# Performance work log

Hardware: AMD Instinct MI355X
Metric: run time of the kernel (lower is better)

The kernel has to match this reference:

```python
import jax, jax.numpy as jnp
from jax import lax
import numpy as np

D_MODEL = 1024
BATCH = 4
SEQ = 4096
DEPTH = 1

NSA_HEADS = 16
NSA_KV_GROUPS = 2
NSA_HEADS_PER_GROUP = NSA_HEADS // NSA_KV_GROUPS
NSA_HEAD_DIM = 64
CMP_BLOCK = 32
CMP_STRIDE = 16
CMP_HIDDEN = 256
SLC_BLOCK = 64
SLC_TOPN = 16
WINDOW = 512
Q_BLOCK = 128
ROPE_THETA = 500000.0
ROPE_DIM = NSA_HEAD_DIM // 4
FORCED_SCORE = 1.0e4

RET_HEADS = 8
RET_KEY_DIM = 64
RET_VAL_DIM = 128
RET_CHUNK = 128
RET_ROPE_THETA = 10000.0

D_FF = 2816
EPS = 1e-6
GN_EPS = 1e-5
NEG_INF = -1e30

NSA_Q_W = NSA_HEADS * NSA_HEAD_DIM
NSA_KV_W = NSA_KV_GROUPS * NSA_HEAD_DIM
NSA_GATE_W = 3 * NSA_HEADS
RET_QK_W = RET_HEADS * RET_KEY_DIM
RET_V_W = RET_HEADS * RET_VAL_DIM
IN_WIDTHS = (NSA_Q_W, NSA_KV_W, NSA_KV_W, NSA_KV_W, NSA_KV_W, NSA_KV_W, NSA_KV_W,
             NSA_GATE_W, RET_QK_W, RET_QK_W, RET_V_W, RET_V_W, 2 * D_MODEL)
D_IN = sum(IN_WIDTHS)


def _rmsnorm(x, g):
    xf = x.astype(jnp.float32)
    y = xf * lax.rsqrt(jnp.mean(xf * xf, axis=-1, keepdims=True) + EPS)
    return (y * g.astype(jnp.float32)).astype(x.dtype)


def _swiglu(x, w_gate, w_up, w_down):
    return (jax.nn.silu(x @ w_gate) * (x @ w_up)) @ w_down


def _rope(x, pos, rot_dim, theta):
    half = rot_dim // 2
    freqs = theta ** (-(jnp.arange(half, dtype=jnp.float32) * 2.0 / rot_dim))
    ang = pos.astype(jnp.float32)[:, None] * freqs[None, :]
    cos = jnp.cos(ang).astype(x.dtype)
    sin = jnp.sin(ang).astype(x.dtype)
    x1 = x[..., :half]
    x2 = x[..., half:rot_dim]
    return jnp.concatenate([x1 * cos - x2 * sin, x2 * cos + x1 * sin, x[..., rot_dim:]], axis=-1)


def _masked_softmax(s, mask):
    s = jnp.where(mask, s.astype(jnp.float32), NEG_INF)
    m = jnp.max(s, axis=-1, keepdims=True)
    p = jnp.where(mask, jnp.exp(s - m), 0.0)
    return p / jnp.maximum(jnp.sum(p, axis=-1, keepdims=True), 1e-20)


def _nsa(q, k_cmp, v_cmp, k_slc, v_slc, k_win, v_win, gates, pos_emb, ck_w1, ck_w2, cv_w1, cv_w2):
    B, G, Hg, S, dh = q.shape
    scale = dh ** -0.5
    pos = jnp.arange(S)
    q = _rope(q, pos, ROPE_DIM, ROPE_THETA)
    k_slc = _rope(k_slc, pos, ROPE_DIM, ROPE_THETA)
    k_win = _rope(k_win, pos, ROPE_DIM, ROPE_THETA)

    n_cmp = (S - CMP_BLOCK) // CMP_STRIDE + 1
    cmp_start = jnp.arange(n_cmp) * CMP_STRIDE
    cmp_end = cmp_start + CMP_BLOCK - 1
    cmp_idx = cmp_start[:, None] + jnp.arange(CMP_BLOCK)[None, :]

    def compress(tok, w1, w2):
        blk = tok[:, :, cmp_idx] + pos_emb
        blk = blk.reshape(B, G, n_cmp, CMP_BLOCK * dh)
        return jax.nn.gelu(blk @ w1) @ w2

    kc = _rope(compress(k_cmp, ck_w1, ck_w2), cmp_end, ROPE_DIM, ROPE_THETA)
    vc = compress(v_cmp, cv_w1, cv_w2)

    n_slc = S // SLC_BLOCK
    s_start = jnp.arange(n_slc) * SLC_BLOCK
    overlap = jnp.clip(jnp.minimum(cmp_start[:, None] + CMP_BLOCK, s_start[None, :] + SLC_BLOCK)
                       - jnp.maximum(cmp_start[:, None], s_start[None, :]), 0, None)
    cmp_to_slc = overlap.astype(jnp.float32) / CMP_BLOCK
    top_n = min(SLC_TOPN, n_slc)

    k_blocks = k_slc.reshape(B, G, n_slc, SLC_BLOCK, dh)
    v_blocks = v_slc.reshape(B, G, n_slc, SLC_BLOCK, dh)
    k_pad = jnp.pad(k_win, ((0, 0), (0, 0), (WINDOW, 0), (0, 0)))
    v_pad = jnp.pad(v_win, ((0, 0), (0, 0), (WINDOW, 0), (0, 0)))
    b_ix = jnp.arange(B)[:, None, None, None]
    g_ix = jnp.arange(G)[None, :, None, None]
    sb = jnp.arange(n_slc)

    def one_block(c):
        q0 = c * Q_BLOCK
        qc = lax.dynamic_slice_in_dim(q, q0, Q_BLOCK, axis=3)
        gc = lax.dynamic_slice_in_dim(gates, q0, Q_BLOCK, axis=3)
        t = q0 + jnp.arange(Q_BLOCK)

        s_c = jnp.einsum('bghqd,bgnd->bghqn', qc, kc) * scale
        p_c = _masked_softmax(s_c, cmp_end[None, :] <= t[:, None])
        o_c = jnp.einsum('bghqn,bgnd->bghqd', p_c.astype(vc.dtype), vc)

        imp = jnp.einsum('bghqn,ns->bgqs', p_c, cmp_to_slc)
        cur = t // SLC_BLOCK
        forced = (sb[None, :] == 0) | (sb[None, :] == cur[:, None]) | (sb[None, :] == cur[:, None] - 1)
        future = sb[None, :] > cur[:, None]
        imp = jnp.where(forced, FORCED_SCORE, jnp.where(future, -FORCED_SCORE, imp))
        _, sel = lax.top_k(imp, top_n)
        k_sel = k_blocks[b_ix, g_ix, sel]
        v_sel = v_blocks[b_ix, g_ix, sel]
        kpos = sel[..., None] * SLC_BLOCK + jnp.arange(SLC_BLOCK)
        s_s = jnp.einsum('bghqd,bgqnkd->bghqnk', qc, k_sel) * scale
        s_s = s_s.reshape(B, G, Hg, Q_BLOCK, top_n * SLC_BLOCK)
        mask_s = (kpos <= t[:, None, None]).reshape(B, G, 1, Q_BLOCK, top_n * SLC_BLOCK)
        p_s = _masked_softmax(s_s, mask_s).reshape(B, G, Hg, Q_BLOCK, top_n, SLC_BLOCK)
        o_s = jnp.einsum('bghqnk,bgqnkd->bghqd', p_s.astype(v_sel.dtype), v_sel)

        kw = lax.dynamic_slice_in_dim(k_pad, q0, WINDOW + Q_BLOCK, axis=2)
        vw = lax.dynamic_slice_in_dim(v_pad, q0, WINDOW + Q_BLOCK, axis=2)
        wpos = q0 - WINDOW + jnp.arange(WINDOW + Q_BLOCK)
        dist = t[:, None] - wpos[None, :]
        mask_w = (wpos[None, :] >= 0) & (dist >= 0) & (dist < WINDOW)
        s_w = jnp.einsum('bghqd,bgkd->bghqk', qc, kw) * scale
        p_w = _masked_softmax(s_w, mask_w)
        o_w = jnp.einsum('bghqk,bgkd->bghqd', p_w.astype(vw.dtype), vw)

        return gc[..., 0:1] * o_c + gc[..., 1:2] * o_s + gc[..., 2:3] * o_w

    out = lax.map(one_block, jnp.arange(S // Q_BLOCK))
    return out.transpose(1, 0, 4, 2, 3, 5).reshape(B, S, G * Hg * dh)


def _retention(q, k, v, gn_gain):
    B, H, S, dk = q.shape
    dv = v.shape[-1]
    C = RET_CHUNK
    N = S // C
    dt = q.dtype
    pos = jnp.arange(S)
    q = _rope(q, pos, dk, RET_ROPE_THETA) * (dk ** -0.5)
    k = _rope(k, pos, dk, RET_ROPE_THETA)
    log_g = jnp.log(1.0 - 2.0 ** (-5.0 - jnp.arange(H, dtype=jnp.float32)))
    i = jnp.arange(C, dtype=jnp.float32)
    diff = i[:, None] - i[None, :]
    decay = jnp.where(diff >= 0, jnp.exp(jnp.maximum(diff, 0.0) * log_g[:, None, None]), 0.0)
    zeta = jnp.exp((C - 1.0 - i)[None, :] * log_g[:, None])
    xi = jnp.exp((i + 1.0)[None, :] * log_g[:, None])
    g_chunk = jnp.exp(C * log_g)

    qc = q.reshape(B, H, N, C, dk)
    kc = k.reshape(B, H, N, C, dk)
    vc = v.reshape(B, H, N, C, dv)
    inner = jnp.einsum('bhncd,bhnkd->bhnck', qc, kc) * decay[None, :, None].astype(dt)
    o_inner = jnp.einsum('bhnck,bhnke->bhnce', inner, vc)
    kv = jnp.einsum('bhncd,bhnce->nbhde', kc * zeta[None, :, None, :, None].astype(dt), vc)
    kv = kv.astype(jnp.float32)

    def step(R, kv_n):
        return g_chunk[None, :, None, None] * R + kv_n, R

    _, R_prev = lax.scan(step, jnp.zeros((B, H, dk, dv), jnp.float32), kv)
    o_cross = jnp.einsum('bhncd,nbhde->bhnce',
                         (qc * xi[None, :, None, :, None].astype(dt)).astype(jnp.float32), R_prev)
    o = (o_inner.astype(jnp.float32) + o_cross).reshape(B, H, S, dv)
    mu = jnp.mean(o, axis=-1, keepdims=True)
    var = jnp.mean(jnp.square(o - mu), axis=-1, keepdims=True)
    on = (o - mu) * lax.rsqrt(var + GN_EPS) * gn_gain.astype(jnp.float32)[None, :, None, :]
    return on.astype(dt).transpose(0, 2, 1, 3).reshape(B, S, H * dv)


def setup_inputs(seed: int = 0) -> dict:
    key = jax.random.key(seed)
    ks = jax.random.split(key, 24)
    f32 = jnp.float32

    def w(k, shape, fan_in):
        return jax.random.normal(k, shape, f32) * (fan_in ** -0.5)

    def gain(k, shape):
        return 1.0 + 0.02 * jax.random.normal(k, shape, f32)

    L = DEPTH
    return {
        "x": jax.random.normal(ks[0], (BATCH, SEQ, D_MODEL), f32),
        "ffn1_norm": gain(ks[1], (L, D_MODEL)),
        "ffn1_w_gate": w(ks[2], (L, D_MODEL, D_FF), D_MODEL),
        "ffn1_w_up": w(ks[3], (L, D_MODEL, D_FF), D_MODEL),
        "ffn1_w_down": w(ks[4], (L, D_FF, D_MODEL), D_FF),
        "mix_norm": gain(ks[5], (L, D_MODEL)),
        "w_in": w(ks[6], (L, D_MODEL, D_IN), D_MODEL),
        "cmp_pos_emb": 0.1 * jax.random.normal(ks[7], (L, CMP_BLOCK, NSA_HEAD_DIM), f32),
        "cmp_k_w1": w(ks[8], (L, CMP_BLOCK * NSA_HEAD_DIM, CMP_HIDDEN), CMP_BLOCK * NSA_HEAD_DIM),
        "cmp_k_w2": w(ks[9], (L, CMP_HIDDEN, NSA_HEAD_DIM), CMP_HIDDEN),
        "cmp_v_w1": w(ks[10], (L, CMP_BLOCK * NSA_HEAD_DIM, CMP_HIDDEN), CMP_BLOCK * NSA_HEAD_DIM),
        "cmp_v_w2": w(ks[11], (L, CMP_HIDDEN, NSA_HEAD_DIM), CMP_HIDDEN),
        "ret_gn_gain": gain(ks[12], (L, RET_HEADS, RET_VAL_DIM)),
        "w_branch_nsa": w(ks[13], (L, NSA_Q_W, D_MODEL), NSA_Q_W),
        "w_branch_ret": w(ks[14], (L, RET_V_W, D_MODEL), RET_V_W),
        "w_out": w(ks[15], (L, D_MODEL, D_MODEL), D_MODEL),
        "ffn2_norm": gain(ks[16], (L, D_MODEL)),
        "ffn2_w_gate": w(ks[17], (L, D_MODEL, D_FF), D_MODEL),
        "ffn2_w_up": w(ks[18], (L, D_MODEL, D_FF), D_MODEL),
        "ffn2_w_down": w(ks[19], (L, D_FF, D_MODEL), D_FF),
        "final_norm": gain(ks[20], (D_MODEL,)),
    }


def reference(x, ffn1_norm, ffn1_w_gate, ffn1_w_up, ffn1_w_down, mix_norm, w_in,
              cmp_pos_emb, cmp_k_w1, cmp_k_w2, cmp_v_w1, cmp_v_w2, ret_gn_gain,
              w_branch_nsa, w_branch_ret, w_out, ffn2_norm, ffn2_w_gate, ffn2_w_up,
              ffn2_w_down, final_norm):
    B, S, _ = x.shape
    G, Hg, dh = NSA_KV_GROUPS, NSA_HEADS_PER_GROUP, NSA_HEAD_DIM
    split_points = [int(p) for p in np.cumsum(IN_WIDTHS)[:-1]]

    def nsa_heads(t):
        return t.reshape(B, S, G, Hg, dh).transpose(0, 2, 3, 1, 4)

    def nsa_kv(t):
        return t.reshape(B, S, G, dh).transpose(0, 2, 1, 3)

    def ret_heads(t, d):
        return t.reshape(B, S, RET_HEADS, d).transpose(0, 2, 1, 3)

    for layer in range(DEPTH):
        h = _rmsnorm(x, ffn1_norm[layer])
        x = x + 0.5 * _swiglu(h, ffn1_w_gate[layer], ffn1_w_up[layer], ffn1_w_down[layer])

        h = _rmsnorm(x, mix_norm[layer])
        proj = h @ w_in[layer]
        (q_a, kc_a, vc_a, ks_a, vs_a, kw_a, vw_a, g_a,
         q_r, k_r, v_r, g_r, g_merge) = jnp.split(proj, split_points, axis=-1)

        nsa_gates = jax.nn.sigmoid(g_a.reshape(B, S, G, Hg, 3).transpose(0, 2, 3, 1, 4))
        a_out = _nsa(nsa_heads(q_a), nsa_kv(kc_a), nsa_kv(vc_a), nsa_kv(ks_a), nsa_kv(vs_a),
                     nsa_kv(kw_a), nsa_kv(vw_a), nsa_gates, cmp_pos_emb[layer],
                     cmp_k_w1[layer], cmp_k_w2[layer], cmp_v_w1[layer], cmp_v_w2[layer])
# ... rest of the reference not shown
```

## Files before the change

### kernel.hip

```cpp
#include <hip/hip_runtime.h>
#include <hip/hip_cooperative_groups.h>
#include <cstdio>
#include <cstdint>
namespace cg = cooperative_groups;

#define LAS __attribute__((address_space(3)))
#define DI __device__ __forceinline__
typedef unsigned short bf16_t;
typedef short bf16x8 __attribute__((ext_vector_type(8)));
typedef short s16x4 __attribute__((ext_vector_type(4)));
typedef float f32x4 __attribute__((ext_vector_type(4)));
typedef float f32x16 __attribute__((ext_vector_type(16)));
typedef unsigned u32x4 __attribute__((ext_vector_type(4)));
typedef unsigned u32x2 __attribute__((ext_vector_type(2)));

constexpr int T = 16384, SEQ = 4096, DM = 1024, FF = 2816, DIN = 6960;
constexpr float EPS = 1e-6f, GN_EPS = 1e-5f;
constexpr float C2 = 0.125f * 1.4426950408889634f;

constexpr size_t MiB = 1u << 20, KiB = 1u << 10;
constexpr size_t WS_SS1 = 0, WS_SS2 = 64 * KiB, WS_SS3 = 128 * KiB, WS_CBIAS = 192 * KiB;
constexpr size_t WS_BAR = 208 * KiB;
constexpr size_t WS_COSN = 256 * KiB, WS_SINN = 384 * KiB, WS_COSR = 512 * KiB, WS_SINR = 1024 * KiB;
constexpr size_t WS_KC = 1536 * KiB, WS_VC = 1792 * KiB;
constexpr size_t WS_BPART = 2 * MiB + 128 * KiB;
constexpr size_t WS_W2K = 2 * MiB, WS_W2V = 2 * MiB + 32 * KiB, WS_W1K = 3 * MiB, WS_W1V = 4 * MiB;
constexpr size_t WS_WGU1 = 5 * MiB, WS_WD1 = 16 * MiB, WS_RP = 5 * MiB;
constexpr size_t WS_WIN = 22 * MiB, WS_WGM = 32 * MiB, WS_WN = 36 * MiB, WS_WR = 38 * MiB, WS_WO = 40 * MiB;
constexpr size_t WS_WGU2 = 42 * MiB, WS_WD2 = 53 * MiB;
constexpr size_t WS_XB = 59 * MiB;
constexpr size_t WS_QA = 91 * MiB, WS_KV = 123 * MiB, WS_QKR = 155 * MiB, WS_VR = 187 * MiB, WS_GR = 219 * MiB, WS_END = 251 * MiB;
constexpr size_t WS_ACT = WS_QA, WS_GATEA = WS_QKR, WS_GATER = WS_GR, WS_MIX = WS_KV;

constexpr int LDS_BYTES = 147456;

DI unsigned f2bf(float f) { unsigned u = __builtin_bit_cast(unsigned, f); return (u + 0x7fffu + ((u >> 16) & 1u)) >> 16; }
typedef float f32x2_t __attribute__((ext_vector_type(2))); typedef __bf16 bf16x2_t __attribute__((ext_vector_type(2)));
DI unsigned pk2(float lo, float hi) { f32x2_t v = {lo, hi}; bf16x2_t b = __builtin_convertvector(v, bf16x2_t); return __builtin_bit_cast(unsigned, b); }
DI float bf2f(unsigned short h) { return __builtin_bit_cast(float, (unsigned)h << 16); }
DI float bflo(unsigned w) { return __builtin_bit_cast(float, w << 16); }
DI float bfhi(unsigned w) { return __builtin_bit_cast(float, w & 0xffff0000u); }
DI int crow(int r, int hi) { return (r & 3) + 8 * (r >> 2) + 4 * hi; }
DI float wave_sum(float v) {
#pragma unroll
    for (int o = 1; o < 64; o <<= 1) v += __shfl_xor(v, o);
    return v;
}
DI float xhalf(float v) {
    unsigned w = __builtin_bit_cast(unsigned, v); asm volatile("" : "+v"(w));
    const auto rr = __builtin_amdgcn_permlane32_swap(__builtin_bit_cast(unsigned, v), w, false, false);
    return __builtin_bit_cast(float, (threadIdx.x & 32) ? rr[0] : rr[1]);
}
DI bf16x8 pack8(const f32x16& x, int s) {
    u32x4 p; p.x = pk2(x[8 * s], x[8 * s + 1]); p.y = pk2(x[8 * s + 2], x[8 * s + 3]); p.z = pk2(x[8 * s + 4], x[8 * s + 5]); p.w = pk2(x[8 * s + 6], x[8 * s + 7]);
    return __builtin_bit_cast(bf16x8, p);
}
#define MFMA32(a, b, c) __builtin_amdgcn_mfma_f32_32x32x16_bf16((a), (b), (c), 0, 0, 0)
typedef short v4i16_t __attribute__((ext_vector_type(4)));
DI s16x4 vtr(const LAS char* p) { return __builtin_bit_cast(s16x4, __builtin_amdgcn_ds_read_tr16_b64_v4i16((LAS v4i16_t*)p)); }
DI bf16x8 cat8(s16x4 lo, s16x4 hi) { return (bf16x8){lo[0], lo[1], lo[2], lo[3], hi[0], hi[1], hi[2], hi[3]}; }
DI float sigmoidf_(float x) { return __builtin_amdgcn_rcpf(1.f + __expf(-x)); }
DI float xsum(float v) { return v + xhalf(v); }
DI float xmax(float v) { return fmaxf(v, xhalf(v)); }
DI int ldim(int p) { return p < 8 ? p : (p < 32 ? p + 8 : (p < 40 ? p - 24 : p)); }

namespace pg8 {
constexpr int BM = 256, BK = 64, HALF = 128, HTB = HALF * BK * 2, STAGE_BYTES = 8 * HTB, NXCD = 8, WGM = 8;
__host__ __device__ __forceinline__ int lds_byte(int r, int c) { const int st = (r >> 4) * 2 + (c >> 5), rr = r & 15, cc = c & 31, ob = rr * 64 + cc * 2; return st * 1024 + (ob ^ (((ob >> 9) & 1) << 5)); }
__host__ __device__ __forceinline__ void stage_rc(int b, int& R, int& C) { const int st = b / 1024, sb = b % 1024, swz = sb ^ (((sb >> 9) & 1) << 5); R = (st >> 1) * 16 + swz / 64; C = (st & 1) * 32 + (swz % 64) / 2; }
__host__ __device__ __forceinline__ int perm32(int rho) { const int n = rho >> 4, i = rho & 15; return 8 * (i >> 2) + 4 * n + (i & 3); }
struct Unit { int pm, pn; };
struct Gemm { const bf16_t* A; const bf16_t* Bt; int lda, K; };
struct StaticOrder {
    int nM, nN, nwg, G, c;
    DI void init(int M, int N, int G_, int c_) { nM = M / BM; nN = N / BM; nwg = nM * nN; G = G_; c = c_; }
    DI bool map(long L, Unit& u) const {
        if (L >= nwg) return false;
        int wgid = (int)L; { const int q = nwg / NXCD, r = nwg % NXCD, xcd = wgid % NXCD, off = wgid / NXCD; wgid = (xcd < r ? xcd * (q + 1) : r * (q + 1) + (xcd - r) * q) + off; }
        const int nig = WGM * nN, gid = wgid / nig, fm = gid * WGM, gsz = (nM - fm) < WGM ? (nM - fm) : WGM;
        u.pm = fm + ((wgid % nig) % gsz); u.pn = (wgid % nig) / gsz; return true;
    }
    DI bool next(int i, Unit& u) const { return map((long)i * G + c, u); }
};
struct GateOrder {
    StaticOrder S;
    DI bool next(int i, Unit& u) const { if (!S.map((long)(i >> 1) * S.G + S.c, u)) return false; u.pn += 4 * (i & 1); return true; }
};

template <class Epi, class Sched>
__device__ __forceinline__ void gemm_phase(LAS unsigned char* lds, const Gemm g, const Sched& S, const Epi& E) {
    const int tid = threadIdx.x, wid = __builtin_amdgcn_readfirstlane(tid >> 6), lane = tid & 63, wr = wid >> 2, wc = wid & 3, fr = lane & 15, fq = lane >> 4;
    const int K = g.K, nt = K / BK, lda = g.lda;
    unsigned voffA[2], voffB[2];
#pragma unroll
    for (int i = 0; i < 2; ++i) { int R, C; stage_rc(tid * 16 + i * 8192, R, C); const int Rb = (R & ~31) + perm32(R & 31);
        voffA[i] = (unsigned)(R * lda + C) * 2u; voffB[i] = (unsigned)(Rb * K + C) * 2u; }
    const size_t kstep = (size_t)(BK * 2);
    const size_t hstepA = (size_t)HALF * lda * 2, hstepB = (size_t)HALF * K * 2;
    const size_t tstepA = 2 * hstepA, tstepB = 2 * hstepB;
    const unsigned ldsw = (unsigned)wid * 1024u;
    const int aoff = lds_byte(wr * 64 + fr, fq * 8), boff = lds_byte(wc * 32 + fr, fq * 8);
#define PG8_SA(b, h) (((b) * 2 + (h)) * HTB)
#define PG8_SB(b, h) ((4 + (b) * 2 + (h)) * HTB)
#define PG8_STAGE(bufoff, gbase, voff) do { _Pragma("unroll") for (int _i = 0; _i < 2; ++_i) \
        __builtin_amdgcn_global_load_lds((const unsigned*)((const char*)(gbase) + (voff)[_i]), (LAS unsigned*)(lds + (bufoff) + ldsw + _i * 8192), 16, 0, 0); } while (0)
#define PG8_LDA(dst, b, h) do { _Pragma("unroll") for (int m = 0; m < 4; ++m) _Pragma("unroll") for (int k = 0; k < 2; ++k) dst[m][k] = *(const LAS bf16x8*)(lds + PG8_SA(b, h) + aoff + m * 2048 + k * 1024); } while (0)
#define PG8_LDB(dst, b, h) do { _Pragma("unroll") for (int n = 0; n < 2; ++n) _Pragma("unroll") for (int k = 0; k < 2; ++k) dst[n][k] = *(const LAS bf16x8*)(lds + PG8_SB(b, h) + boff + n * 2048 + k * 1024); } while (0)
#define PG8_MMA(ai, bj, At, Bt) do { __builtin_amdgcn_s_setprio(1); _Pragma("unroll") for (int m = 0; m < 4; ++m) _Pragma("unroll") for (int n = 0; n < 2; ++n) _Pragma("unroll") for (int k = 0; k < 2; ++k) \
        acc[ai][bj][m][n] = __builtin_amdgcn_mfma_f32_16x16x32_bf16(Bt[n][k], At[m][k], acc[ai][bj][m][n], 0, 0, 0); __builtin_amdgcn_s_setprio(0); } while (0)
#define PG8_WAIT_V(n) asm volatile("s_waitcnt vmcnt(" #n ")" ::: "memory")
#define PG8_WAIT_L(n) asm volatile("s_waitcnt lgkmcnt(" #n ")" ::: "memory")
#define PG8_BAR __builtin_amdgcn_s_barrier()
#define PG8_SCHED __builtin_amdgcn_sched_barrier(0)
    Unit cur, nxt; int ui = 0;
    if (!S.next(0, cur)) return;
    f32x4 acc[2][2][4][2];
#pragma unroll
    for (int a = 0; a < 2; ++a)
#pragma unroll
        for (int b = 0; b < 2; ++b)
#pragma unroll
            for (int m = 0; m < 4; ++m)
#pragma unroll
                for (int n = 0; n < 2; ++n) acc[a][b][m][n] = (f32x4){0.f, 0.f, 0.f, 0.f};
    bf16x8 At[4][2], B0[2][2], B1[2][2];
    const char* cA = (const char*)g.A + (size_t)cur.pm * tstepA; const char* cB = (const char*)g.Bt + (size_t)cur.pn * tstepB;
    PG8_STAGE(PG8_SB(0, 0), cB, voffB); PG8_STAGE(PG8_SB(0, 1), cB + hstepB, voffB); PG8_STAGE(PG8_SA(0, 0), cA, voffA); PG8_STAGE(PG8_SA(0, 1), cA + hstepA, voffA);
    if (wr == 1) PG8_BAR;
    PG8_WAIT_V(2); PG8_BAR;
    PG8_STAGE(PG8_SB(1, 0), cB + kstep, voffB); PG8_STAGE(PG8_SA(1, 0), cA + kstep, voffA); PG8_STAGE(PG8_SB(1, 1), cB + hstepB + kstep, voffB);
    PG8_WAIT_V(6); PG8_BAR;
    for (;;) {
        const bool has_next = S.next(ui + 1, nxt);
        const char* nA = has_next ? (const char*)g.A + (size_t)nxt.pm * tstepA : cA; const char* nB = has_next ? (const char*)g.Bt + (size_t)nxt.pn * tstepB : cB;
        for (int t = 0; t < nt; t += 2) {
            const bool last = (t == nt - 2);
            const char* a1 = cA + (size_t)(t + 1) * kstep;
            const char* a2 = last ? nA : cA + (size_t)(t + 2) * kstep; const char* b2 = last ? nB : cB + (size_t)(t + 2) * kstep;
            const char* a3 = a2 + kstep; const char* b3 = b2 + kstep;
            PG8_LDB(B0, 0, 0); PG8_LDB(B1, 0, 1); PG8_SCHED; PG8_LDA(At, 0, 0); PG8_STAGE(PG8_SA(1, 1), a1 + hstepA, voffA);
            PG8_WAIT_V(8); PG8_WAIT_L(0); PG8_BAR; PG8_MMA(0, 0, At, B0); PG8_MMA(0, 1, At, B1); PG8_BAR; PG8_SCHED;
            PG8_LDA(At, 0, 1); PG8_STAGE(PG8_SB(0, 0), b2, voffB); PG8_STAGE(PG8_SB(0, 1), b2 + hstepB, voffB); PG8_STAGE(PG8_SA(0, 0), a2, voffA);
            PG8_WAIT_V(8); PG8_WAIT_L(0); PG8_BAR; PG8_MMA(1, 0, At, B0); PG8_MMA(1, 1, At, B1); PG8_BAR; PG8_SCHED;
            PG8_LDB(B0, 1, 0); PG8_LDB(B1, 1, 1); PG8_SCHED; PG8_LDA(At, 1, 0); PG8_STAGE(PG8_SA(0, 1), a2 + hstepA, voffA);
            PG8_WAIT_V(8); PG8_WAIT_L(0); PG8_BAR; PG8_MMA(0, 0, At, B0); PG8_MMA(0, 1, At, B1); PG8_BAR; PG8_SCHED;
            PG8_LDA(At, 1, 1); PG8_STAGE(PG8_SB(1, 0), b3, voffB); PG8_STAGE(PG8_SB(1, 1), b3 + hstepB, voffB); PG8_STAGE(PG8_SA(1, 0), a3, voffA);
            PG8_WAIT_V(8); PG8_WAIT_L(0); PG8_BAR; PG8_MMA(1, 0, At, B0); PG8_MMA(1, 1, At, B1); PG8_BAR; PG8_SCHED;
        }
        if (wr == 0) PG8_BAR;
        E(acc, cur, wr, wc, fr, fq);
        if (!has_next) break;
#pragma unroll
        for (int a = 0; a < 2; ++a)
#pragma unroll
            for (int b = 0; b < 2; ++b)
#pragma unroll
                for (int m = 0; m < 4; ++m)
#pragma unroll
                    for (int n = 0; n < 2; ++n) acc[a][b][m][n] = (f32x4){0.f, 0.f, 0.f, 0.f};
        cur = nxt; cA = nA; cB = nB; ++ui;
        if (wr == 1) PG8_BAR;
    }
    PG8_WAIT_V(0);
    PG8_BAR;
#undef PG8_SA
#undef PG8_SB
#undef PG8_STAGE
#undef PG8_LDA
#undef PG8_LDB
#undef PG8_MMA
#undef PG8_WAIT_V
#undef PG8_WAIT_L
#undef PG8_BAR
#undef PG8_SCHED
}
typedef f32x4 Acc[2][2][4][2];
DI void st16(bf16_t* p, f32x4 a, f32x4 b) { u32x4 w; w.x = pk2(a[0], a[1]); w.y = pk2(a[2], a[3]); w.z = pk2(b[0], b[1]); w.w = pk2(b[2], b[3]); *(u32x4*)p = w; }

struct EpiSwiGLU {
    bf16_t* ACT; const float* ss;
    DI void operator()(const Acc& acc, const Unit& u, int wr, int wc, int fr, int fq) const {
        float ssv[8];
#pragma unroll
        for (int i = 0; i < 8; ++i) ssv[i] = ss[u.pm * BM + (i >> 2) * HALF + wr * 64 + (i & 3) * 16 + fr];
        __builtin_amdgcn_sched_barrier(0);
#pragma unroll
        for (int ai = 0; ai < 2; ++ai)
#pragma unroll
            for (int m = 0; m < 4; ++m) {
                const int row = u.pm * BM + ai * HALF + wr * 64 + m * 16 + fr;
                const float rs = rsqrtf(ssv[ai * 4 + m] * (1.f / DM) + EPS);
                f32x4 o[2];
// ... 11 lines not shown
#pragma unroll
        for (int ai = 0; ai < 2; ++ai) {
            f32x4 xv[4][2][2]; u32x4 xw[4][2];
#pragma unroll
            for (int m = 0; m < 4; ++m)
#pragma unroll
                for (int bj = 0; bj < 2; ++bj) { const size_t off = (size_t)(u.pm * BM + ai * HALF + wr * 64 + m * 16 + fr) * DM + u.pn * BM + bj * HALF + wc * 32 + fq * 8;
                    if (IN16) xw[m][bj] = *(const u32x4*)(xin16 + off);
                    else { xv[m][bj][0] = *(const f32x4*)(xin32 + off); xv[m][bj][1] = *(const f32x4*)(xin32 + off + 4); } }
            __builtin_amdgcn_sched_barrier(0);
#pragma unroll
            for (int m = 0; m < 4; ++m) {
                const int row = u.pm * BM + ai * HALF + wr * 64 + m * 16 + fr;
                float sq = 0.f;
#pragma unroll
                for (int bj = 0; bj < 2; ++bj) {
                    const size_t off = (size_t)row * DM + u.pn * BM + bj * HALF + wc * 32 + fq * 8;
                    f32x4 x0, x1;
                    if (IN16) { const u32x4 w = xw[m][bj]; x0 = (f32x4){bflo(w.x), bfhi(w.x), bflo(w.y), bfhi(w.y)}; x1 = (f32x4){bflo(w.z), bfhi(w.z), bflo(w.w), bfhi(w.w)}; }
                    else { x0 = xv[m][bj][0]; x1 = xv[m][bj][1]; }
                    x0 = x0 + acc[ai][bj][m][0] * scale; x1 = x1 + acc[ai][bj][m][1] * scale;
                    if (OUT32) { *(f32x4*)(xout + off) = x0; *(f32x4*)(xout + off + 4) = x1; }
                    if (OUT16) st16(xb + off, x0, x1);
                    if (SS) sq += (x0[0] * x0[0] + x0[1] * x0[1]) + (x0[2] * x0[2] + x0[3] * x0[3]) + (x1[0] * x1[0] + x1[1] * x1[1]) + (x1[2] * x1[2] + x1[3] * x1[3]);
                }
                if (SS) { sq += __shfl_xor(sq, 16); sq += __shfl_xor(sq, 32); if (fq == 0) atomicAdd(ss + row, sq); }
            }
        }
    }
};
struct EpiProj {
    bf16_t *QA, *KV, *QKR, *VR, *GR; const float* ss; const float *cosN, *sinN, *cosR, *sinR;
    DI void operator()(const Acc& acc, const Unit& u, int wr, int wc, int fr, int fq) const {
        const int t = u.pn;
        float ssv[8];
#pragma unroll
        for (int i = 0; i < 8; ++i) ssv[i] = ss[u.pm * BM + (i >> 2) * HALF + wr * 64 + (i & 3) * 16 + fr];
        __builtin_amdgcn_sched_barrier(0);
#pragma unroll
        for (int ai = 0; ai < 2; ++ai)
#pragma unroll
          for (int mp = 0; mp < 2; ++mp) {
            f32x4 csv[2][2], snv[2][2];
            if (t <= 4) { if (fq == 0) {
#pragma unroll
                for (int r2 = 0; r2 < 2; ++r2)
#pragma unroll
                    for (int n = 0; n < 2; ++n) { const int pos2 = (u.pm * BM + ai * HALF + wr * 64 + (2 * mp + r2) * 16 + fr) & (SEQ - 1); csv[r2][n] = *(const f32x4*)(cosN + pos2 * 8 + 4 * n); snv[r2][n] = *(const f32x4*)(sinN + pos2 * 8 + 4 * n); } }
            } else if (t >= 7 && t < 11) {
#pragma unroll
                for (int r2 = 0; r2 < 2; ++r2)
#pragma unroll
                    for (int n = 0; n < 2; ++n) { const int pos2 = (u.pm * BM + ai * HALF + wr * 64 + (2 * mp + r2) * 16 + fr) & (SEQ - 1); csv[r2][n] = *(const f32x4*)(cosR + pos2 * 32 + 8 * fq + 4 * n); snv[r2][n] = *(const f32x4*)(sinR + pos2 * 32 + 8 * fq + 4 * n); }
            }
            __builtin_amdgcn_sched_barrier(0);
#pragma unroll
            for (int r2 = 0; r2 < 2; ++r2) {
                const int m = 2 * mp + r2;
                const int row = u.pm * BM + ai * HALF + wr * 64 + m * 16 + fr;
                const float rs = rsqrtf(ssv[ai * 4 + m] * (1.f / DM) + EPS);
                const int pos = row & (SEQ - 1);
                f32x4 v[2][2];
#pragma unroll
                for (int bj = 0; bj < 2; ++bj)
#pragma unroll
                    for (int n = 0; n < 2; ++n) v[bj][n] = acc[ai][bj][m][n] * rs;
                bf16_t* dst; int c0, c1;
                if (t <= 4) {
                    if (fq == 0) {
#pragma unroll
                        for (int n = 0; n < 2; ++n) { const f32x4 cs = csv[r2][n], sn = snv[r2][n];
                            const f32x4 lo = v[0][n], hi = v[1][n]; v[0][n] = lo * cs - hi * sn; v[1][n] = hi * cs + lo * sn; }
                    }
                    if (t < 4) {
#pragma unroll
// ... 59 lines not shown
                        for (int j = 0; j < 4; ++j) o[n][j] = sigmoidf_(acc[ai][bj][m][n][j] * rs);
                    st16(dst + (size_t)row * DM + ct + bj * HALF + wc * 32 + fq * 8, o[0], o[1]); }
            }
    }
};
template <bool ADD> struct EpiMix {
    const bf16_t* G_; bf16_t* MIX;
    DI void operator()(const Acc& acc, const Unit& u, int wr, int wc, int fr, int fq) const {
#pragma unroll
        for (int ai = 0; ai < 2; ++ai) {
            u32x4 gv[4][2], pv[4][2];
#pragma unroll
            for (int m = 0; m < 4; ++m)
#pragma unroll
                for (int bj = 0; bj < 2; ++bj) { const size_t off = (size_t)(u.pm * BM + ai * HALF + wr * 64 + m * 16 + fr) * DM + u.pn * BM + bj * HALF + wc * 32 + fq * 8;
                    gv[m][bj] = *(const u32x4*)(G_ + off); pv[m][bj] = (u32x4){0u, 0u, 0u, 0u}; if (ADD) pv[m][bj] = *(const u32x4*)(MIX + off); }
            __builtin_amdgcn_sched_barrier(0);
#pragma unroll
            for (int m = 0; m < 4; ++m) {
                const int row = u.pm * BM + ai * HALF + wr * 64 + m * 16 + fr;
#pragma unroll
                for (int bj = 0; bj < 2; ++bj) {
                    const size_t off = (size_t)row * DM + u.pn * BM + bj * HALF + wc * 32 + fq * 8;
                    const u32x4 gw = gv[m][bj];
                    const u32x4 pw = pv[m][bj];
                    f32x4 o0, o1;
                    o0[0] = bflo(gw.x) * acc[ai][bj][m][0][0]; o0[1] = bfhi(gw.x) * acc[ai][bj][m][0][1]; o0[2] = bflo(gw.y) * acc[ai][bj][m][0][2]; o0[3] = bfhi(gw.y) * acc[ai][bj][m][0][3];
                    o1[0] = bflo(gw.z) * acc[ai][bj][m][1][0]; o1[1] = bfhi(gw.z) * acc[ai][bj][m][1][1]; o1[2] = bflo(gw.w) * acc[ai][bj][m][1][2]; o1[3] = bfhi(gw.w) * acc[ai][bj][m][1][3];
                    if (ADD) { o0[0] += bflo(pw.x); o0[1] += bfhi(pw.x); o0[2] += bflo(pw.y); o0[3] += bfhi(pw.y); o1[0] += bflo(pw.z); o1[1] += bfhi(pw.z); o1[2] += bflo(pw.w); o1[3] += bfhi(pw.w); }
                    st16(MIX + off, o0, o1);
                }
            }
        }
    }
};
}

struct Args { const float* in[21]; float* out; unsigned char* ws; int ph_lo, ph_hi; };

DI void tr_item(const float* W, int ldw, int K, bf16_t* WT, int drow0, int scol4, const float* ksc, int k0, LAS float* scr, int lane) {
    const int kq = lane >> 4, n4 = 4 * (lane & 15);
    f32x4 v[16];
#pragma unroll
    for (int i = 0; i < 16; ++i) v[i] = scol4 >= 0 ? *(const f32x4*)(W + (size_t)(k0 + 4 * i + kq) * ldw + scol4) : (f32x4){0.f, 0.f, 0.f, 0.f};
#pragma unroll
    for (int i = 0; i < 16; ++i) { LAS float* d = scr + (4 * i + kq) * 65 + n4; d[0] = v[i].x; d[1] = v[i].y; d[2] = v[i].z; d[3] = v[i].w; }
    asm volatile("s_waitcnt lgkmcnt(0)" ::: "memory");
    const int c = lane & 7, nl = lane >> 3;
    f32x4 s0 = (f32x4){1.f, 1.f, 1.f, 1.f}, s1 = s0;
    if (ksc) { s0 = *(const f32x4*)(ksc + k0 + 8 * c); s1 = *(const f32x4*)(ksc + k0 + 8 * c + 4); }
#pragma unroll
    for (int j = 0; j < 8; ++j) { const int n = nl + 8 * j; const LAS float* p = scr + (8 * c) * 65 + n;
        u32x4 o; o.x = pk2(p[0 * 65] * s0.x, p[1 * 65] * s0.y); o.y = pk2(p[2 * 65] * s0.z, p[3 * 65] * s0.w); o.z = pk2(p[4 * 65] * s1.x, p[5 * 65] * s1.y); o.w = pk2(p[6 * 65] * s1.z, p[7 * 65] * s1.w);
        *(u32x4*)(WT + (size_t)(drow0 + n) * K + k0 + 8 * c) = o; }
    asm volatile("s_waitcnt lgkmcnt(0)" ::: "memory");
}
DI int win_src(int nrow) {
    const int t = nrow >> 8, rr = nrow & 255, bj = rr >> 7, wc = (rr >> 5) & 3, c = rr & 31;
    if (t < 4) return (4 * t + wc) * 64 + ldim(32 * bj + c);
    if (t == 4) return (wc < 2 ? 1280 + wc * 64 : 1536 + (wc - 2) * 64) + ldim(32 * bj + c);
    if (t == 5) return rr < 128 ? 1024 + rr : 1152 + rr - 128;
    if (t == 6) return rr < 128 ? 1408 + rr : 1664 + rr - 128;
    if (t < 9) return 1840 + (4 * (t - 7) + wc) * 64 + 32 * bj + c;
    if (t < 11) return 2352 + (4 * (t - 9) + wc) * 64 + 32 * bj + c;
    if (t < 15) return 2864 + (t - 11) * 256 + rr;
    if (t < 19) return 3888 + (t - 15) * 256 + rr;
// ... 589 lines not shown
    __syncthreads();
}

__global__ void __launch_bounds__(512, 2) fwd_mega(Args args) {
    extern __shared__ __attribute__((aligned(16))) unsigned char lds_raw[];
    LAS unsigned char* lds = (LAS unsigned char*)lds_raw;
    cg::grid_group grid = cg::this_grid();
    const int tid = threadIdx.x, lane = tid & 63, wave = __builtin_amdgcn_readfirstlane(tid >> 6);
    const int G = gridDim.x, bx = blockIdx.x;
    const int gw = bx * 8 + wave, NGW = G * 8;
    unsigned char* ws = args.ws;
    const int lo = args.ph_lo, hi_ = args.ph_hi;
#define IN(k) (lo <= (k) && (k) < hi_)
    volatile LAS unsigned* bst = (volatile LAS unsigned*)(lds + LDS_BYTES - 64);
    if (tid < 16) bst[tid] = 0u;
    __syncthreads();
    XcdBarrier xbar = xcd_barrier_post((unsigned*)(ws + WS_BAR), bst);
    if (args.ph_lo == 12345) grid.sync();
#define SEAM(k) do { if (IN(k) && IN((k) + 1)) xcd_barrier(xbar); } while (0)
    float* ss1 = (float*)(ws + WS_SS1); float* ss2 = (float*)(ws + WS_SS2); float* ss3 = (float*)(ws + WS_SS3);
    bf16_t* XB = (bf16_t*)(ws + WS_XB); bf16_t* ACT = (bf16_t*)(ws + WS_ACT);

#ifndef PROBE
#define PROBE 0
#endif
    if (IN(0)) phase_prep(args, lds, gw, NGW, wave, lane);
    if (PROBE == 5) { xcd_barrier(xbar); phase_prep(args, lds, gw, NGW, wave, lane); }
    if (PROBE == 4) { for (int i = 0; i < 10; ++i) xcd_barrier(xbar); }
    SEAM(0);

    if (IN(1)) {
#pragma unroll 1
        for (int rep = 0; rep < (PROBE == 1 ? 2 : 1); ++rep) {
        pg8::Gemm g{XB, (const bf16_t*)(ws + WS_WGU1), DM, DM}; pg8::StaticOrder S; S.init(T, 2 * FF, G, bx);
        pg8::EpiSwiGLU E{ACT, ss1}; pg8::gemm_phase(lds, g, S, E);
        }
        { const int nfull = (22 * 64) % G;
          if (nfull > 0 && nfull < G) { if (bx >= nfull) prep_transposes<1>(args, lds, (bx - nfull) * 8 + wave, (G - nfull) * 8, wave, lane); }
          else prep_transposes<1>(args, lds, gw, NGW, wave, lane); }
    }
    SEAM(1);
    if (IN(2)) {
        pg8::Gemm g{ACT, (const bf16_t*)(ws + WS_WD1), FF, FF}; pg8::StaticOrder S; S.init(T, DM, G, bx);
        pg8::EpiResid<true, false, true, true> E{nullptr, XB, nullptr, XB, ss2, 0.5f}; pg8::gemm_phase(lds, g, S, E);
    }
    SEAM(2);
    if (IN(3)) {
        pg8::Gemm g{XB, (const bf16_t*)(ws + WS_WIN), DM, DM}; pg8::StaticOrder S; S.init(T, 5120, G, bx);
        pg8::EpiProj E{(bf16_t*)(ws + WS_QA), (bf16_t*)(ws + WS_KV), (bf16_t*)(ws + WS_QKR), (bf16_t*)(ws + WS_VR), (bf16_t*)(ws + WS_GR), ss2,
                       (const float*)(ws + WS_COSN), (const float*)(ws + WS_SINN), (const float*)(ws + WS_COSR), (const float*)(ws + WS_SINR)};
        pg8::gemm_phase(lds, g, S, E);
    }
    SEAM(3);
    if (IN(4)) {
        if (PROBE == 2) { for (int it = bx; it < 256; it += G) { if (it < 128) compress_item(args, lds, it, tid, wave, lane); else retstate_item(args, lds, it - 128, tid, wave, lane); } }
        for (int it = bx; it < 256; it += G) { if (it < 128) compress_item(args, lds, it, tid, wave, lane); else retstate_item(args, lds, it - 128, tid, wave, lane); }
    }
    SEAM(4);
    if (IN(5)) {
        for (int vc = bx; vc < 256; vc += G) {
            const int bg = vc >> 5, j = vc & 31;
            const int qts[4] = {127 - j, 64 + j, 63 - j, j};
            if (PROBE == 3) {
#pragma unroll 1
                for (int i = 0; i < 4; ++i) nsa_item<PEXP>(args, lds, bg * 128 + qts[i], tid, wave, lane, true);
            }
#pragma unroll 1
            for (int i = 0; i < 4; ++i) nsa_item(args, lds, bg * 128 + qts[i], tid, wave, lane);
            if (PROBE == 6) {
#pragma unroll 1
                for (int i = 0; i < 2; ++i) retout_item(args, lds, vc * 2 + i, tid, wave, lane, true);
            }
#pragma unroll 1
            for (int i = 0; i < 2; ++i) retout_item(args, lds, vc * 2 + i, tid, wave, lane);
        }
    }
    SEAM(5);
    if (IN(6)) {
        { pg8::Gemm g{XB, (const bf16_t*)(ws + WS_WGM), DM, DM}; pg8::GateOrder S; S.S.init(T, DM, G, bx);
          pg8::EpiGate E{(bf16_t*)(ws + WS_GATEA), (bf16_t*)(ws + WS_GATER), ss2}; pg8::gemm_phase(lds, g, S, E); }
        { pg8::Gemm g{(const bf16_t*)(ws + WS_QA), (const bf16_t*)(ws + WS_WN), DM, DM}; pg8::StaticOrder S; S.init(T, DM, G, bx);
          pg8::EpiMix<false> E{(const bf16_t*)(ws + WS_GATEA), (bf16_t*)(ws + WS_MIX)}; pg8::gemm_phase(lds, g, S, E); }
        { pg8::Gemm g{(const bf16_t*)(ws + WS_VR), (const bf16_t*)(ws + WS_WR), DM, DM}; pg8::StaticOrder S; S.init(T, DM, G, bx);
          pg8::EpiMix<true> E{(const bf16_t*)(ws + WS_GATER), (bf16_t*)(ws + WS_MIX)}; pg8::gemm_phase(lds, g, S, E); }
    }
    SEAM(6);
    if (IN(7)) {
        pg8::Gemm g{(const bf16_t*)(ws + WS_MIX), (const bf16_t*)(ws + WS_WO), DM, DM}; pg8::StaticOrder S; S.init(T, DM, G, bx);
        pg8::EpiResid<true, false, true, true> E{nullptr, XB, nullptr, XB, ss3, 1.0f}; pg8::gemm_phase(lds, g, S, E);
    }
    SEAM(7);
    if (IN(8)) {
        pg8::Gemm g{XB, (const bf16_t*)(ws + WS_WGU2), DM, DM}; pg8::StaticOrder S; S.init(T, 2 * FF, G, bx);
        pg8::EpiSwiGLU E{ACT, ss3}; pg8::gemm_phase(lds, g, S, E);
    }
    SEAM(8);
    if (IN(9)) {
        pg8::Gemm g{ACT, (const bf16_t*)(ws + WS_WD2), FF, FF}; pg8::StaticOrder S; S.init(T, DM, G, bx);
        pg8::EpiResid<true, false, true, false> E{nullptr, XB, nullptr, XB, nullptr, 0.5f}; pg8::gemm_phase(lds, g, S, E);
    }
    SEAM(9);
    if (IN(10)) {
        const float* gf = args.in[20];
        f32x4 gg[2][2];
#pragma unroll
        for (int j = 0; j < 2; ++j) { gg[j][0] = *(const f32x4*)(gf + 512 * j + 8 * lane); gg[j][1] = *(const f32x4*)(gf + 512 * j + 8 * lane + 4); }
        for (int m0 = gw; m0 < T; m0 += 2 * NGW) {
            const int m1 = (m0 + NGW < T) ? m0 + NGW : m0;
            u32x4 w0[2], w1[2];
#pragma unroll
            for (int j = 0; j < 2; ++j) { w0[j] = *(const u32x4*)(XB + (size_t)m0 * DM + 512 * j + 8 * lane); w1[j] = *(const u32x4*)(XB + (size_t)m1 * DM + 512 * j + 8 * lane); }
            f32x4 a0[2][2], a1[2][2]; float s0 = 0.f, s1 = 0.f;
#pragma unroll
            for (int j = 0; j < 2; ++j) {
                a0[j][0] = (f32x4){bflo(w0[j].x), bfhi(w0[j].x), bflo(w0[j].y), bfhi(w0[j].y)}; a0[j][1] = (f32x4){bflo(w0[j].z), bfhi(w0[j].z), bflo(w0[j].w), bfhi(w0[j].w)};
                a1[j][0] = (f32x4){bflo(w1[j].x), bfhi(w1[j].x), bflo(w1[j].y), bfhi(w1[j].y)}; a1[j][1] = (f32x4){bflo(w1[j].z), bfhi(w1[j].z), bflo(w1[j].w), bfhi(w1[j].w)};
#pragma unroll
                for (int h = 0; h < 2; ++h) { s0 += (a0[j][h].x * a0[j][h].x + a0[j][h].y * a0[j][h].y) + (a0[j][h].z * a0[j][h].z + a0[j][h].w * a0[j][h].w);
                                              s1 += (a1[j][h].x * a1[j][h].x + a1[j][h].y * a1[j][h].y) + (a1[j][h].z * a1[j][h].z + a1[j][h].w * a1[j][h].w); }
            }
            const float rs0 = rsqrtf(wave_sum(s0) * (1.f / DM) + EPS), rs1 = rsqrtf(wave_sum(s1) * (1.f / DM) + EPS);
#pragma unroll
            for (int j = 0; j < 2; ++j)
#pragma unroll
                for (int h = 0; h < 2; ++h) {
                    *(f32x4*)(args.out + (size_t)m0 * DM + 512 * j + 8 * lane + 4 * h) = a0[j][h] * rs0 * gg[j][h];
                    if (m1 != m0) *(f32x4*)(args.out + (size_t)m1 * DM + 512 * j + 8 * lane + 4 * h) = a1[j][h] * rs1 * gg[j][h];
                }
        }
    }
#undef IN
// ... 32 lines not shown
```

Baseline: 1.306 ms.

## Fuse NSA and retention branch GEMMs into one accumulating paired pass

The two branch projections (NSA output times W_nsa, retention output times W_ret) are merged into one GEMM phase. A new PairOrder scheduler alternates the two operand sets on the same output tile, and the accumulator is kept across the pair. The new epilogue scales the first product by gate_a/gate_r, then multiplies the summed result by gate_r and stores the mixed tile once. This drops one read-modify-write of the MIX buffer and one epilogue pass, but it divides by a clamped gate value, which can cost precision. The projection epilogue also loads its scale values per sub-tile instead of hoisting them all up front.

```diff
diff --git a/kernel.hip b/kernel.hip
--- a/kernel.hip
+++ b/kernel.hip
@@ -40,6 +40,7 @@
 DI float bf2f(unsigned short h) { return __builtin_bit_cast(float, (unsigned)h << 16); }
 DI float bflo(unsigned w) { return __builtin_bit_cast(float, w << 16); }
 DI float bfhi(unsigned w) { return __builtin_bit_cast(float, w & 0xffff0000u); }
+DI int lane_id() { return (int)__builtin_amdgcn_mbcnt_hi(~0u, __builtin_amdgcn_mbcnt_lo(~0u, 0u)); }
 DI int crow(int r, int hi) { return (r & 3) + 8 * (r >> 2) + 4 * hi; }
 DI float wave_sum(float v) {
 #pragma unroll
@@ -69,8 +70,8 @@
 __host__ __device__ __forceinline__ int lds_byte(int r, int c) { const int st = (r >> 4) * 2 + (c >> 5), rr = r & 15, cc = c & 31, ob = rr * 64 + cc * 2; return st * 1024 + (ob ^ (((ob >> 9) & 1) << 5)); }
 __host__ __device__ __forceinline__ void stage_rc(int b, int& R, int& C) { const int st = b / 1024, sb = b % 1024, swz = sb ^ (((sb >> 9) & 1) << 5); R = (st >> 1) * 16 + swz / 64; C = (st & 1) * 32 + (swz % 64) / 2; }
 __host__ __device__ __forceinline__ int perm32(int rho) { const int n = rho >> 4, i = rho & 15; return 8 * (i >> 2) + 4 * n + (i & 3); }
-struct Unit { int pm, pn; };
-struct Gemm { const bf16_t* A; const bf16_t* Bt; int lda, K; };
+struct Unit { int pm, pn, sel; };
+struct Gemm { const bf16_t* A; const bf16_t* Bt; int lda, K; const bf16_t* A2; const bf16_t* Bt2; };
 struct StaticOrder {
     int nM, nN, nwg, G, c;
     DI void init(int M, int N, int G_, int c_) { nM = M / BM; nN = N / BM; nwg = nM * nN; G = G_; c = c_; }
@@ -78,7 +79,7 @@
         if (L >= nwg) return false;
         int wgid = (int)L; { const int q = nwg / NXCD, r = nwg % NXCD, xcd = wgid % NXCD, off = wgid / NXCD; wgid = (xcd < r ? xcd * (q + 1) : r * (q + 1) + (xcd - r) * q) + off; }
         const int nig = WGM * nN, gid = wgid / nig, fm = gid * WGM, gsz = (nM - fm) < WGM ? (nM - fm) : WGM;
-        u.pm = fm + ((wgid % nig) % gsz); u.pn = (wgid % nig) / gsz; return true;
+        u.pm = fm + ((wgid % nig) % gsz); u.pn = (wgid % nig) / gsz; u.sel = 0; return true;
     }
     DI bool next(int i, Unit& u) const { return map((long)i * G + c, u); }
 };
@@ -87,6 +88,12 @@
     DI bool next(int i, Unit& u) const { if (!S.map((long)(i >> 1) * S.G + S.c, u)) return false; u.pn += 4 * (i & 1); return true; }
 };
 
+struct PairOrder {
+    StaticOrder S;
+    DI bool next(int i, Unit& u) const { if (!S.map((long)(i >> 1) * S.G + S.c, u)) return false; u.sel = i & 1; return true; }
+};
+template <class E> DI auto keep_acc(const E& e, const Unit& u, int) -> decltype(e.keep(u)) { return e.keep(u); }
+template <class E> DI bool keep_acc(const E&, const Unit&, long) { return false; }
 template <class Epi, class Sched>
 __device__ __forceinline__ void gemm_phase(LAS unsigned char* lds, const Gemm g, const Sched& S, const Epi& E) {
     const int tid = threadIdx.x, wid = __builtin_amdgcn_readfirstlane(tid >> 6), lane = tid & 63, wr = wid >> 2, wc = wid & 3, fr = lane & 15, fq = lane >> 4;
@@ -124,7 +131,7 @@
 #pragma unroll
                 for (int n = 0; n < 2; ++n) acc[a][b][m][n] = (f32x4){0.f, 0.f, 0.f, 0.f};
     bf16x8 At[4][2], B0[2][2], B1[2][2];
-    const char* cA = (const char*)g.A + (size_t)cur.pm * tstepA; const char* cB = (const char*)g.Bt + (size_t)cur.pn * tstepB;
+    const char* cA = (const char*)(cur.sel ? g.A2 : g.A) + (size_t)cur.pm * tstepA; const char* cB = (const char*)(cur.sel ? g.Bt2 : g.Bt) + (size_t)cur.pn * tstepB;
     PG8_STAGE(PG8_SB(0, 0), cB, voffB); PG8_STAGE(PG8_SB(0, 1), cB + hstepB, voffB); PG8_STAGE(PG8_SA(0, 0), cA, voffA); PG8_STAGE(PG8_SA(0, 1), cA + hstepA, voffA);
     if (wr == 1) PG8_BAR;
     PG8_WAIT_V(2); PG8_BAR;
@@ -132,7 +139,7 @@
     PG8_WAIT_V(6); PG8_BAR;
     for (;;) {
         const bool has_next = S.next(ui + 1, nxt);
-        const char* nA = has_next ? (const char*)g.A + (size_t)nxt.pm * tstepA : cA; const char* nB = has_next ? (const char*)g.Bt + (size_t)nxt.pn * tstepB : cB;
+        const char* nA = has_next ? (const char*)(nxt.sel ? g.A2 : g.A) + (size_t)nxt.pm * tstepA : cA; const char* nB = has_next ? (const char*)(nxt.sel ? g.Bt2 : g.Bt) + (size_t)nxt.pn * tstepB : cB;
         for (int t = 0; t < nt; t += 2) {
             const bool last = (t == nt - 2);
             const char* a1 = cA + (size_t)(t + 1) * kstep;
@@ -150,6 +157,7 @@
         if (wr == 0) PG8_BAR;
         E(acc, cur, wr, wc, fr, fq);
         if (!has_next) break;
+        if (!keep_acc(E, cur, 0)) {
 #pragma unroll
         for (int a = 0; a < 2; ++a)
 #pragma unroll
@@ -158,6 +166,7 @@
                 for (int m = 0; m < 4; ++m)
 #pragma unroll
                     for (int n = 0; n < 2; ++n) acc[a][b][m][n] = (f32x4){0.f, 0.f, 0.f, 0.f};
+        }
         cur = nxt; cA = nA; cB = nB; ++ui;
         if (wr == 1) PG8_BAR;
     }
@@ -235,15 +244,14 @@
 struct EpiProj {
     bf16_t *QA, *KV, *QKR, *VR, *GR; const float* ss; const float *cosN, *sinN, *cosR, *sinR;
     DI void operator()(const Acc& acc, const Unit& u, int wr, int wc, int fr, int fq) const {
+        asm volatile("" : "+v"(fr));
         const int t = u.pn;
-        float ssv[8];
-#pragma unroll
-        for (int i = 0; i < 8; ++i) ssv[i] = ss[u.pm * BM + (i >> 2) * HALF + wr * 64 + (i & 3) * 16 + fr];
-        __builtin_amdgcn_sched_barrier(0);
 #pragma unroll
         for (int ai = 0; ai < 2; ++ai)
 #pragma unroll
           for (int mp = 0; mp < 2; ++mp) {
+            float ssv[8];
+            ssv[ai * 4 + 2 * mp] = ss[u.pm * BM + ai * HALF + wr * 64 + (2 * mp) * 16 + fr]; ssv[ai * 4 + 2 * mp + 1] = ss[u.pm * BM + ai * HALF + wr * 64 + (2 * mp + 1) * 16 + fr];
             f32x4 csv[2][2], snv[2][2];
             if (t <= 4) { if (fq == 0) {
 #pragma unroll
@@ -369,6 +377,43 @@
                 }
             }
         }
+    }
+};
+struct EpiMixFused {
+    const bf16_t *GA_, *GR_; bf16_t* MIX;
+    DI bool keep(const Unit& u) const { return u.sel == 0; }
+    DI void operator()(Acc& acc, const Unit& u, int wr, int wc, int fr, int fq) const {
+#pragma unroll
+        for (int ai = 0; ai < 2; ++ai)
+#pragma unroll
+          for (int mp = 0; mp < 2; ++mp) {
+            u32x4 gv[2][2], hv[2][2];
+#pragma unroll
+            for (int r2 = 0; r2 < 2; ++r2)
+#pragma unroll
+                for (int bj = 0; bj < 2; ++bj) { const size_t off = (size_t)(u.pm * BM + ai * HALF + wr * 64 + (2 * mp + r2) * 16 + fr) * DM + u.pn * BM + bj * HALF + wc * 32 + fq * 8;
+                    hv[r2][bj] = *(const u32x4*)(GR_ + off); if (u.sel == 0) gv[r2][bj] = *(const u32x4*)(GA_ + off); }
+            __builtin_amdgcn_sched_barrier(0);
+#pragma unroll
+            for (int r2 = 0; r2 < 2; ++r2)
+#pragma unroll
+                for (int bj = 0; bj < 2; ++bj) {
+                    const int m = 2 * mp + r2;
+                    const u32x4 h = hv[r2][bj];
+                    f32x4 r0 = (f32x4){bflo(h.x), bfhi(h.x), bflo(h.y), bfhi(h.y)}, r1 = (f32x4){bflo(h.z), bfhi(h.z), bflo(h.w), bfhi(h.w)};
+#pragma unroll
+                    for (int j = 0; j < 4; ++j) { r0[j] = fmaxf(r0[j], 1e-30f); r1[j] = fmaxf(r1[j], 1e-30f); }
+                    if (u.sel == 0) {
+                        const u32x4 g = gv[r2][bj];
+                        const f32x4 a0 = (f32x4){bflo(g.x), bfhi(g.x), bflo(g.y), bfhi(g.y)}, a1 = (f32x4){bflo(g.z), bfhi(g.z), bflo(g.w), bfhi(g.w)};
+#pragma unroll
+                        for (int j = 0; j < 4; ++j) { acc[ai][bj][m][0][j] *= a0[j] * __builtin_amdgcn_rcpf(r0[j]); acc[ai][bj][m][1][j] *= a1[j] * __builtin_amdgcn_rcpf(r1[j]); }
+                    } else {
+                        const size_t off = (size_t)(u.pm * BM + ai * HALF + wr * 64 + m * 16 + fr) * DM + u.pn * BM + bj * HALF + wc * 32 + fq * 8;
+                        st16(MIX + off, acc[ai][bj][m][0] * r0, acc[ai][bj][m][1] * r1);
+                    }
+                }
+          }
     }
 };
 }
@@ -1024,7 +1069,7 @@
     if (IN(1)) {
 #pragma unroll 1
         for (int rep = 0; rep < (PROBE == 1 ? 2 : 1); ++rep) {
-        pg8::Gemm g{XB, (const bf16_t*)(ws + WS_WGU1), DM, DM}; pg8::StaticOrder S; S.init(T, 2 * FF, G, bx);
+        pg8::Gemm g{XB, (const bf16_t*)(ws + WS_WGU1), DM, DM, nullptr, nullptr}; pg8::StaticOrder S; S.init(T, 2 * FF, G, bx);
         pg8::EpiSwiGLU E{ACT, ss1}; pg8::gemm_phase(lds, g, S, E);
         }
         { const int nfull = (22 * 64) % G;
@@ -1033,12 +1078,12 @@
     }
     SEAM(1);
     if (IN(2)) {
-        pg8::Gemm g{ACT, (const bf16_t*)(ws + WS_WD1), FF, FF}; pg8::StaticOrder S; S.init(T, DM, G, bx);
+        pg8::Gemm g{ACT, (const bf16_t*)(ws + WS_WD1), FF, FF, nullptr, nullptr}; pg8::StaticOrder S; S.init(T, DM, G, bx);
         pg8::EpiResid<true, false, true, true> E{nullptr, XB, nullptr, XB, ss2, 0.5f}; pg8::gemm_phase(lds, g, S, E);
     }
     SEAM(2);
     if (IN(3)) {
-        pg8::Gemm g{XB, (const bf16_t*)(ws + WS_WIN), DM, DM}; pg8::StaticOrder S; S.init(T, 5120, G, bx);
+        pg8::Gemm g{XB, (const bf16_t*)(ws + WS_WIN), DM, DM, nullptr, nullptr}; pg8::StaticOrder S; S.init(T, 5120, G, bx);
         pg8::EpiProj E{(bf16_t*)(ws + WS_QA), (bf16_t*)(ws + WS_KV), (bf16_t*)(ws + WS_QKR), (bf16_t*)(ws + WS_VR), (bf16_t*)(ws + WS_GR), ss2,
                        (const float*)(ws + WS_COSN), (const float*)(ws + WS_SINN), (const float*)(ws + WS_COSR), (const float*)(ws + WS_SINR)};
         pg8::gemm_phase(lds, g, S, E);
@@ -1069,26 +1114,25 @@
     }
     SEAM(5);
     if (IN(6)) {
-        { pg8::Gemm g{XB, (const bf16_t*)(ws + WS_WGM), DM, DM}; pg8::GateOrder S; S.S.init(T, DM, G, bx);
+        { pg8::Gemm g{XB, (const bf16_t*)(ws + WS_WGM), DM, DM, nullptr, nullptr}; pg8::GateOrder S; S.S.init(T, DM, G, bx);
           pg8::EpiGate E{(bf16_t*)(ws + WS_GATEA), (bf16_t*)(ws + WS_GATER), ss2}; pg8::gemm_phase(lds, g, S, E); }
-        { pg8::Gemm g{(const bf16_t*)(ws + WS_QA), (const bf16_t*)(ws + WS_WN), DM, DM}; pg8::StaticOrder S; S.init(T, DM, G, bx);
-          pg8::EpiMix<false> E{(const bf16_t*)(ws + WS_GATEA), (bf16_t*)(ws + WS_MIX)}; pg8::gemm_phase(lds, g, S, E); }
-        { pg8::Gemm g{(const bf16_t*)(ws + WS_VR), (const bf16_t*)(ws + WS_WR), DM, DM}; pg8::StaticOrder S; S.init(T, DM, G, bx);
-          pg8::EpiMix<true> E{(const bf16_t*)(ws + WS_GATER), (bf16_t*)(ws + WS_MIX)}; pg8::gemm_phase(lds, g, S, E); }
+        { pg8::Gemm g{(const bf16_t*)(ws + WS_QA), (const bf16_t*)(ws + WS_WN), DM, DM, (const bf16_t*)(ws + WS_VR), (const bf16_t*)(ws + WS_WR)};
+          pg8::PairOrder S; S.S.init(T, DM, G, bx);
+          pg8::EpiMixFused E{(const bf16_t*)(ws + WS_GATEA), (const bf16_t*)(ws + WS_GATER), (bf16_t*)(ws + WS_MIX)}; pg8::gemm_phase(lds, g, S, E); }
     }
     SEAM(6);
     if (IN(7)) {
-        pg8::Gemm g{(const bf16_t*)(ws + WS_MIX), (const bf16_t*)(ws + WS_WO), DM, DM}; pg8::StaticOrder S; S.init(T, DM, G, bx);
+        pg8::Gemm g{(const bf16_t*)(ws + WS_MIX), (const bf16_t*)(ws + WS_WO), DM, DM, nullptr, nullptr}; pg8::StaticOrder S; S.init(T, DM, G, bx);
         pg8::EpiResid<true, false, true, true> E{nullptr, XB, nullptr, XB, ss3, 1.0f}; pg8::gemm_phase(lds, g, S, E);
     }
     SEAM(7);
     if (IN(8)) {
-        pg8::Gemm g{XB, (const bf16_t*)(ws + WS_WGU2), DM, DM}; pg8::StaticOrder S; S.init(T, 2 * FF, G, bx);
+        pg8::Gemm g{XB, (const bf16_t*)(ws + WS_WGU2), DM, DM, nullptr, nullptr}; pg8::StaticOrder S; S.init(T, 2 * FF, G, bx);
         pg8::EpiSwiGLU E{ACT, ss3}; pg8::gemm_phase(lds, g, S, E);
     }
     SEAM(8);
     if (IN(9)) {
-        pg8::Gemm g{ACT, (const bf16_t*)(ws + WS_WD2), FF, FF}; pg8::StaticOrder S; S.init(T, DM, G, bx);
+        pg8::Gemm g{ACT, (const bf16_t*)(ws + WS_WD2), FF, FF, nullptr, nullptr}; pg8::StaticOrder S; S.init(T, DM, G, bx);
         pg8::EpiResid<true, false, true, false> E{nullptr, XB, nullptr, XB, nullptr, 0.5f}; pg8::gemm_phase(lds, g, S, E);
     }
     SEAM(9);
```

Measured after the change: 1.295 ms. No clear change (-0.8%).
